# Performance work log

Hardware: AMD Instinct MI355X
Metric: run time of the kernel (lower is better)

Reference implementation:

```python
import math
import jax, jax.numpy as jnp
from jax import lax
import numpy as np

D_MODEL = 1024
BATCH = 8
SEQ = 8192
DEPTH = 1

GRID_W = 64
CTX_LEN = 256
DA_HEADS = 8
DA_DH = 64
DA_DV = 2 * DA_DH
Q_BLOCK = 128
GLA_HEADS = 4
GLA_DK = D_MODEL // (2 * GLA_HEADS)
GLA_DV = D_MODEL // GLA_HEADS
GLA_GATE_RANK = 16
GLA_GATE_NORM = 16.0
GLA_CHUNK = 64
D_FF = 4 * D_MODEL
ROPE_THETA = 10000.0
ROPE_AXIS_DIM = DA_DH // 2
N_BRANCH = 2
N_MOD = 6
EPS = 1e-6
IN_WIDTHS = (DA_HEADS * 2 * DA_DH,
             DA_HEADS * 2 * DA_DH,
             DA_HEADS * DA_DV,
             GLA_HEADS * GLA_DK,
             GLA_HEADS * GLA_DK,
             GLA_HEADS * GLA_DV,
             2 * GLA_GATE_RANK,
             GLA_HEADS * GLA_DV,
             N_BRANCH * D_MODEL)
D_IN = sum(IN_WIDTHS)


def rms_norm(x, gain):
    xf = x.astype(jnp.float32)
    y = xf * lax.rsqrt(jnp.mean(xf * xf, axis=-1, keepdims=True) + EPS)
    return (y * gain.astype(jnp.float32)).astype(x.dtype)


def modulate(x, shift, scale):
    return x * (1.0 + scale) + shift


def axial_angles(T):
    rows = T // GRID_W
    r, col = jnp.meshgrid(jnp.arange(rows), jnp.arange(GRID_W), indexing='ij')
    inv = ROPE_THETA ** (-jnp.arange(0, ROPE_AXIS_DIM, 2, dtype=jnp.float32) / ROPE_AXIS_DIM)
    ang_r = r.reshape(-1, 1).astype(jnp.float32) * inv
    ang_c = col.reshape(-1, 1).astype(jnp.float32) * inv
    return ang_r, ang_c


def rotate_half_pairs(x, ang):
    cos = jnp.cos(ang)[:, None, None, :].astype(x.dtype)
    sin = jnp.sin(ang)[:, None, None, :].astype(x.dtype)
    x1, x2 = jnp.split(x, 2, axis=-1)
    return jnp.concatenate([x1 * cos - x2 * sin, x2 * cos + x1 * sin], axis=-1)


def axial_rope(x, ang_r, ang_c):
    return jnp.concatenate([rotate_half_pairs(x[..., :ROPE_AXIS_DIM], ang_r),
                            rotate_half_pairs(x[..., ROPE_AXIS_DIM:], ang_c)], axis=-1)


def diff_attend(q, k, v, lam):
    B, Tq = q.shape[:2]
    nblk = Tq // Q_BLOCK
    qb = q.reshape(B, nblk, Q_BLOCK, DA_HEADS, 2, DA_DH).swapaxes(0, 1)
    scale = DA_DH ** -0.5

    def block(qi):
        s = jnp.einsum('bqhcd,bkhcd->bhcqk', qi, k).astype(jnp.float32) * scale
        p = jax.nn.softmax(s, axis=-1)
        p = p[:, :, 0] - lam * p[:, :, 1]
        return jnp.einsum('bhqk,bkhe->bqhe', p.astype(v.dtype), v)

    o = lax.map(block, qb)
    return o.swapaxes(0, 1).reshape(B, Tq, DA_HEADS, DA_DV)


def gla_chunk_scan(q, k, v, g, state):
    B, H, T, _ = q.shape
    dv = v.shape[-1]
    n = T // GLA_CHUNK

    def chunks(a):
        return jnp.moveaxis(a.astype(jnp.float32).reshape(B, H, n, GLA_CHUNK, a.shape[-1]), 2, 0)

    tri = jnp.tril(jnp.ones((GLA_CHUNK, GLA_CHUNK), dtype=bool))[:, :, None]

    def step(S, inp):
        qc, kc, vc, gc = inp
        b = jnp.cumsum(gc, axis=2)
        o_inter = jnp.einsum('bhik,bhkv->bhiv', qc * jnp.exp(b), S)
        diff = b[:, :, :, None, :] - b[:, :, None, :, :]
        decay = jnp.where(tri, jnp.exp(jnp.where(tri, diff, 0.0)), 0.0)
        A = jnp.einsum('bhik,bhjk,bhijk->bhij', qc, kc, decay)
        o_intra = jnp.einsum('bhij,bhjv->bhiv', A, vc)
        b_last = b[:, :, -1:]
        S = jnp.exp(b_last)[:, :, 0, :, None] * S + jnp.einsum(
            'bhjk,bhjv->bhkv', kc * jnp.exp(b_last - b), vc)
        return S, o_inter + o_intra

    S, o = lax.scan(step, state.astype(jnp.float32), (chunks(q), chunks(k), chunks(v), chunks(g)))
    return jnp.moveaxis(o, 0, 2).reshape(B, H, T, dv), S


def gla_final_state(k, v, g):
    b = jnp.cumsum(g.astype(jnp.float32), axis=2)
    w = jnp.exp(b[:, :, -1:] - b)
    return jnp.einsum('bhtk,bhtv->bhkv', k.astype(jnp.float32) * w, v.astype(jnp.float32))


def flip_t(a):
    return jnp.flip(a, axis=2)


def gla_bidir(q, k, v, g_f, g_b, S_f, S_b):
    o_f, _ = gla_chunk_scan(q, k, v, g_f, S_f)
    o_b, _ = gla_chunk_scan(flip_t(q), flip_t(k), flip_t(v), flip_t(g_b), S_b)
    return o_f + flip_t(o_b)


def project(h, w_in, w_gate_up, b_gate_up):
    B, T = h.shape[:2]
    parts = jnp.split(h @ w_in, np.cumsum(IN_WIDTHS)[:-1].tolist(), axis=-1)
    da_q, da_k, da_v, gq, gk, gv, g_low, g_out, merge = parts
    da_q = da_q.reshape(B, T, DA_HEADS, 2, DA_DH)
    da_k = da_k.reshape(B, T, DA_HEADS, 2, DA_DH)
    da_v = da_v.reshape(B, T, DA_HEADS, DA_DV)

    def heads(a, d):
        return a.reshape(B, T, GLA_HEADS, d).transpose(0, 2, 1, 3)

    gq = heads(gq, GLA_DK) * (GLA_DK ** -0.5)
    gk = heads(gk, GLA_DK)
    gv = heads(gv, GLA_DV)
    gate = jnp.einsum('btzr,zrk->btzk', g_low.reshape(B, T, 2, GLA_GATE_RANK), w_gate_up) + b_gate_up
    gate = jax.nn.log_sigmoid(gate.astype(jnp.float32)) / GLA_GATE_NORM
    g_f = heads(gate[:, :, 0], GLA_DK)
    g_b = heads(gate[:, :, 1], GLA_DK)
    return da_q, da_k, da_v, gq, gk, gv, g_f, g_b, g_out, merge


def finish_and_merge(o_da, o_gla, g_out, merge, p, lam_init):
    B, T = o_da.shape[:2]
    y_da = (rms_norm(o_da, p['da_head_norm']) * (1.0 - lam_init)).reshape(B, T, DA_HEADS * DA_DV)
    o_gla = jnp.swapaxes(o_gla, 1, 2).astype(g_out.dtype)
    y_gla = (rms_norm(o_gla, p['gla_head_norm'])
             * jax.nn.silu(g_out.reshape(B, T, GLA_HEADS, GLA_DV))).reshape(B, T, GLA_HEADS * GLA_DV)
    gates = jax.nn.sigmoid(merge).reshape(B, T, N_BRANCH, D_MODEL)
    y = gates[:, :, 0] * (y_da @ p['w_branch_da']) + gates[:, :, 1] * (y_gla @ p['w_branch_gla'])
    return y @ p['w_out']


def sq_relu_mlp(h, w_ff1, w_ff2):
    return jnp.square(jax.nn.relu(h @ w_ff1)) @ w_ff2


def trunk_layer(x, ctx, mod_lat, mod_ctx, p, layer_idx, update_ctx):
    T = x.shape[1]
    lam_init = 0.8 - 0.6 * math.exp(-0.3 * layer_idx)
    f32 = jnp.float32
    lam = (jnp.exp(jnp.sum(p['lambda_q1'].astype(f32) * p['lambda_k1'].astype(f32)))
           - jnp.exp(jnp.sum(p['lambda_q2'].astype(f32) * p['lambda_k2'].astype(f32))) + lam_init)
    sh1, sc1, gt1, sh2, sc2, gt2 = jnp.split(mod_lat, N_MOD, axis=-1)
    csh1, csc1, cgt1, csh2, csc2, cgt2 = jnp.split(mod_ctx, N_MOD, axis=-1)

    h = modulate(rms_norm(x, p['pre_norm1']), sh1, sc1)
    hc = modulate(rms_norm(ctx, p['pre_norm1']), csh1, csc1)
    da_q, da_k, da_v, gq, gk, gv, g_f, g_b, g_out, merge = project(h, p['w_in'], p['w_gate_up'], p['b_gate_up'])
    cda_q, cda_k, cda_v, cgq, cgk, cgv, cg_f, cg_b, cg_out, cmerge = project(hc, p['w_in'], p['w_gate_up'], p['b_gate_up'])

    ang_r, ang_c = axial_angles(T)
    q_lat = axial_rope(da_q, ang_r, ang_c)
    k_lat = axial_rope(da_k, ang_r, ang_c)
    k_all = jnp.concatenate([k_lat, cda_k], axis=1)
    v_all = jnp.concatenate([da_v, cda_v], axis=1)
    o_da = diff_attend(q_lat, k_all, v_all, lam)

    S_f = gla_final_state(cgk, cgv, cg_f)
    S_b = gla_final_state(flip_t(cgk), flip_t(cgv), flip_t(cg_b))
    o_gla = gla_bidir(gq, gk, gv, g_f, g_b, S_f, S_b)

    y = finish_and_merge(o_da, o_gla, g_out, merge, p, lam_init)
    x_new = x + gt1 * rms_norm(y, p['post_norm1'])

    h2 = modulate(rms_norm(x_new, p['pre_norm2']), sh2, sc2)
    x_new = x_new + gt2 * rms_norm(sq_relu_mlp(h2, p['w_ff1'], p['w_ff2']), p['post_norm2'])

    if update_ctx:
        o_da_c = diff_attend(cda_q, cda_k, cda_v, lam)
        zero_state = jnp.zeros_like(S_f)
        o_gla_c = gla_bidir(cgq, cgk, cgv, cg_f, cg_b, zero_state, zero_state)
        yc = finish_and_merge(o_da_c, o_gla_c, cg_out, cmerge, p, lam_init)
        ctx = ctx + cgt1 * rms_norm(yc, p['post_norm1'])
        hc2 = modulate(rms_norm(ctx, p['pre_norm2']), csh2, csc2)
        ctx = ctx + cgt2 * rms_norm(sq_relu_mlp(hc2, p['w_ff1'], p['w_ff2']), p['post_norm2'])
    return x_new, ctx


def setup_inputs(seed: int = 0) -> dict:
    key = jax.random.key(seed)
    ks = jax.random.split(key, 26)
    D = D_MODEL
    nrm = jax.random.normal
    f32 = jnp.float32

    def gain(k, d):
        return 1.0 + 0.05 * nrm(k, (DEPTH, d), f32)

    return {
        'x': nrm(ks[0], (BATCH, SEQ, D), f32),
        'c': nrm(ks[1], (BATCH, D), f32),
        'ctx': nrm(ks[2], (BATCH, CTX_LEN, D), f32),
        'c_ctx': nrm(ks[3], (D,), f32),
        'w_mod': nrm(ks[4], (DEPTH, D, N_MOD * D), f32) * (0.5 * D ** -0.5),
        'b_mod': 0.01 * nrm(ks[5], (DEPTH, N_MOD * D), f32),
        'pre_norm1': gain(ks[6], D),
        'w_in': nrm(ks[7], (DEPTH, D, D_IN), f32) * D ** -0.5,
        'w_gate_up': nrm(ks[8], (DEPTH, 2, GLA_GATE_RANK, GLA_HEADS * GLA_DK), f32) * GLA_GATE_RANK ** -0.5,
        'b_gate_up': 0.1 * nrm(ks[9], (DEPTH, 2, GLA_HEADS * GLA_DK), f32),
        'lambda_q1': 0.1 * nrm(ks[10], (DEPTH, DA_DH), f32),
        'lambda_k1': 0.1 * nrm(ks[11], (DEPTH, DA_DH), f32),
        'lambda_q2': 0.1 * nrm(ks[12], (DEPTH, DA_DH), f32),
        'lambda_k2': 0.1 * nrm(ks[13], (DEPTH, DA_DH), f32),
        'da_head_norm': gain(ks[14], DA_DV),
        'gla_head_norm': gain(ks[15], GLA_DV),
        'w_branch_da': nrm(ks[16], (DEPTH, DA_HEADS * DA_DV, D), f32) * (DA_HEADS * DA_DV) ** -0.5,
        'w_branch_gla': nrm(ks[17], (DEPTH, GLA_HEADS * GLA_DV, D), f32) * (GLA_HEADS * GLA_DV) ** -0.5,
        'w_out': nrm(ks[18], (DEPTH, D, D), f32) * D ** -0.5,
        'post_norm1': gain(ks[19], D),
        'pre_norm2': gain(ks[20], D),
        'w_ff1': nrm(ks[21], (DEPTH, D, D_FF), f32) * D ** -0.5,
        'w_ff2': nrm(ks[22], (DEPTH, D_FF, D), f32) * D_FF ** -0.5,
        'post_norm2': gain(ks[23], D),
    }


def reference(x, c, ctx, c_ctx, w_mod, b_mod, pre_norm1, w_in, w_gate_up, b_gate_up,
              lambda_q1, lambda_k1, lambda_q2, lambda_k2, da_head_norm, gla_head_norm,
              w_branch_da, w_branch_gla, w_out, post_norm1, pre_norm2, w_ff1, w_ff2, post_norm2):
    for layer in range(DEPTH):
        mod_lat = (jax.nn.silu(c) @ w_mod[layer] + b_mod[layer])[:, None, :]
        mod_ctx = (jax.nn.silu(c_ctx) @ w_mod[layer] + b_mod[layer])[None, None, :]
        p = {
            'pre_norm1': pre_norm1[layer], 'w_in': w_in[layer],
            'w_gate_up': w_gate_up[layer], 'b_gate_up': b_gate_up[layer],
            'lambda_q1': lambda_q1[layer], 'lambda_k1': lambda_k1[layer],
            'lambda_q2': lambda_q2[layer], 'lambda_k2': lambda_k2[layer],
            'da_head_norm': da_head_norm[layer], 'gla_head_norm': gla_head_norm[layer],
            'w_branch_da': w_branch_da[layer], 'w_branch_gla': w_branch_gla[layer],
            'w_out': w_out[layer], 'post_norm1': post_norm1[layer],
            'pre_norm2': pre_norm2[layer], 'w_ff1': w_ff1[layer], 'w_ff2': w_ff2[layer],
            'post_norm2': post_norm2[layer],
        }
        x, ctx = trunk_layer(x, ctx, mod_lat, mod_ctx, p, layer, layer + 1 < DEPTH)
    return x
```

## Files before the change

kernel.hip:

```cpp
#include <hip/hip_runtime.h>
#include <hip/hip_cooperative_groups.h>
#include <cstdio>
namespace cg = cooperative_groups;

typedef unsigned short bf16_t;
typedef short bf16x8 __attribute__((ext_vector_type(8)));
typedef float f32x16 __attribute__((ext_vector_type(16)));
typedef float f32x4 __attribute__((ext_vector_type(4)));
typedef float f32x2 __attribute__((ext_vector_type(2)));
typedef __bf16 bf2_t __attribute__((ext_vector_type(2)));
typedef _Float16 h4_t __attribute__((ext_vector_type(4)));

#define DI __device__ __forceinline__
#define MFMA32(a, b, c) __builtin_amdgcn_mfma_f32_32x32x16_bf16((a), (b), (c), 0, 0, 0)

constexpr int NT = 512;
constexpr int TLAT = 8192, NB = 8, NLAT = 65536, NROW = 67584, TKV = 8448;
constexpr float EPS = 1e-6f;
constexpr size_t MiB = 1048576;
constexpr size_t OFF_WIN = 0;
constexpr size_t OFF_WDA = OFF_WIN + 8448ull * 1024 * 2;
constexpr size_t OFF_WGLA = OFF_WDA + 2 * MiB;
constexpr size_t OFF_WOUT = OFF_WGLA + 2 * MiB;
constexpr size_t OFF_WFF1 = OFF_WOUT + 2 * MiB;
constexpr size_t OFF_WFF2 = OFF_WFF1 + 8 * MiB;
constexpr size_t OFF_MODP = OFF_WFF2 + 8 * MiB;
constexpr size_t OFF_ROPE = OFF_MODP + 16ull * 9 * 6144 * 4;
constexpr size_t OFF_GLOW = OFF_ROPE + 16384;
constexpr size_t OFF_KMAX = OFF_GLOW + 67584ull * 32 * 4;
constexpr size_t OFF_BAR = OFF_KMAX + 1024;
constexpr size_t R_H = 64 * MiB;
constexpr size_t R_Q = R_H + 132 * MiB;
constexpr size_t R_K = R_Q + 128 * MiB;
constexpr size_t R_VT = R_K + 132 * MiB;
constexpr size_t R_GQ = R_VT + 132 * MiB;
constexpr size_t R_GK = R_GQ + 64 * MiB;
constexpr size_t R_GVT = R_GK + 66 * MiB;
constexpr size_t R_SG = R_GVT + 132 * MiB;
constexpr size_t WS_END = R_SG + 128 * MiB;
static_assert(OFF_BAR + 1024 <= R_H, "small region overflow");
static_assert(WS_END <= 1024 * MiB, "workspace overflow");
constexpr size_t R_BF = R_Q;
constexpr size_t R_BB = R_Q + 66 * MiB;
constexpr size_t R_OF = R_K + 4 * MiB;
constexpr size_t R_OB = R_VT;
constexpr size_t R_YGLA = R_SG;
constexpr size_t R_Y = R_GVT;
constexpr size_t R_Y2 = R_SG;
constexpr size_t R_H2 = R_H;
constexpr size_t R_U = R_Q;
constexpr size_t R_Y3 = R_GVT;

struct Params {
    const float *x, *c, *ctx, *c_ctx, *w_mod, *b_mod, *pre_norm1, *w_in, *w_gate_up, *b_gate_up;
    const float *lq1, *lk1, *lq2, *lk2, *da_hn, *gla_hn, *w_bda, *w_bgla, *w_out, *post_norm1, *pre_norm2, *w_ff1, *w_ff2, *post_norm2;
    float* out;
    char* ws;
};

DI unsigned pk2(float a, float b) { f32x2 v = {a, b}; bf2_t r = __builtin_convertvector(v, bf2_t); return __builtin_bit_cast(unsigned, r); }
DI bf16_t bf1(float a) { __bf16 r = (__bf16)a; return __builtin_bit_cast(unsigned short, r); }
DI float bflo(unsigned v) { return __uint_as_float(v << 16); }
DI float bfhi(unsigned v) { return __uint_as_float(v & 0xffff0000u); }
// ... 7 lines not shown

template <int MODE>
DI void repack(const float* __restrict__ src, int K, int Nsrc, bf16_t* __restrict__ dst, int Nd, long gtid, long gsz) {
    const long total = (long)Nd * (K / 8);
    for (long it = gtid; it < total; it += gsz) {
        const int n = (int)(it % Nd), kc = (int)(it / Nd);
        int col = n; bool valid = true;
        if (MODE == 1) { if (n < 5120) col = n; else if (n < 8192) col = n + 32; else if (n < 8224) col = n - 8192 + 5120; else valid = false; }
        float v[8];
#pragma unroll
        for (int j = 0; j < 8; ++j) v[j] = valid ? src[(size_t)(kc * 8 + j) * Nsrc + col] : 0.f;
        uint4 o; o.x = pk2(v[0], v[1]); o.y = pk2(v[2], v[3]); o.z = pk2(v[4], v[5]); o.w = pk2(v[6], v[7]);
        *(uint4*)(dst + (size_t)n * K + kc * 8) = o;
    }
}

DI void sincos_acc(float a, float& s, float& c) {
    const float q = rintf(a * 0.63661977236758134f);
    float r = fmaf(-q, 1.5703125f, a); r = fmaf(-q, 4.837512969970703125e-4f, r); r = fmaf(-q, 7.54978995489188216e-8f, r);
    const float r2 = r * r;
    const float sp = r + r * r2 * (-1.6666666666e-1f + r2 * (8.3333333333e-3f + r2 * (-1.98412698e-4f + r2 * 2.7557319e-6f)));
    const float cp = 1.0f + r2 * (-0.5f + r2 * (4.16666666667e-2f + r2 * (-1.38888888889e-3f + r2 * (2.48015873e-5f + r2 * -2.75573192e-7f))));
    const int qi = ((int)q) & 3;
    s = (qi == 0) ? sp : (qi == 1) ? cp : (qi == 2) ? -sp : -cp;
    c = (qi == 0) ? cp : (qi == 1) ? -sp : (qi == 2) ? -cp : sp;
}

DI void phase_prep(const Params& p, char* smem) {
    const int tid = get_tid();
    const long gsz = (long)gridDim.x * NT, gtid = (long)blockIdx.x * NT + tid;
    char* ws = p.ws;
    repack<1>(p.w_in, 1024, 8224, (bf16_t*)(ws + OFF_WIN), 8448, gtid, gsz);
    repack<0>(p.w_bda, 1024, 1024, (bf16_t*)(ws + OFF_WDA), 1024, gtid, gsz);
    if (gtid < 256) ((float*)(ws + OFF_KMAX))[gtid] = 0.f;
    if (gtid < 2048) {
        const int pos = (int)gtid >> 4, f = (int)gtid & 15;
        const float inv = exp2f(-(float)f * (13.287712379549449f / 16.0f));
        float s, c; sincos_acc((float)pos * inv, s, c);
        float* rt = (float*)(ws + OFF_ROPE);
        rt[gtid] = c; rt[2048 + gtid] = s;
    }
    float* sil = (float*)smem;
    float* modp = (float*)(ws + OFF_MODP);
    for (int item = blockIdx.x; item < 192; item += gridDim.x) {
        const int cb = item % 12, ks = item / 12;
        __syncthreads();
        for (int i = tid; i < 9 * 64; i += NT) {
            const int r = i >> 6, kk = i & 63;
            const float v = (r < 8) ? p.c[r * 1024 + ks * 64 + kk] : p.c_ctx[ks * 64 + kk];
            sil[i] = v * sigmoidf_(v);
        }
        __syncthreads();
        const int n = cb * 512 + tid;
        float acc[9];
#pragma unroll
        for (int r = 0; r < 9; ++r) acc[r] = 0.f;
        for (int kk = 0; kk < 64; ++kk) {
            const float w = p.w_mod[(size_t)(ks * 64 + kk) * 6144 + n];
#pragma unroll
            for (int r = 0; r < 9; ++r) acc[r] = fmaf(sil[r * 64 + kk], w, acc[r]);
        }
#pragma unroll
        for (int r = 0; r < 9; ++r) modp[(size_t)(ks * 9 + r) * 6144 + n] = acc[r];
    }
}

DI void load_mod(const Params& p, int r, int which, float* dst) {
// ... 111 lines not shown
        LDB8(B0, 1, 0); SCHED8; LDA8(At, 1, 0); STAGE_A(0, 1, t + 2);
        WAIT_L(8); BAR8; WAIT_L(0); MMA8(0, 0, At, B0); BAR8; SCHED8;
        LDB8(B1, 1, 1); STAGE_B(1, 0, t + 3);
        BAR8; WAIT_L(0); MMA8(0, 1, At, B1); BAR8;
        LDA8(At, 1, 1); STAGE_A(1, 0, t + 3);
        BAR8; WAIT_L(0); MMA8(1, 0, At, B0); BAR8; SCHED8;
        STAGE_B(1, 1, t + 3);
        WAIT_V(6); BAR8; MMA8(1, 1, At, B1); BAR8;
    }
    {
        LDB8(B0, 0, 0); LDA8(At, 0, 0); STAGE_A(1, 1, nt - 1);
        BAR8; WAIT_L(0); MMA8(0, 0, At, B0); BAR8;
        LDB8(B1, 0, 1); BAR8; WAIT_L(0); MMA8(0, 1, At, B1); BAR8;
        LDA8(At, 0, 1); WAIT_V(4); BAR8; WAIT_L(0); MMA8(1, 0, At, B0); MMA8(1, 1, At, B1); BAR8;
    }
    {
        LDB8(B0, 1, 0); LDA8(At, 1, 0); WAIT_V(2); BAR8; WAIT_L(0); MMA8(0, 0, At, B0); BAR8;
        LDB8(B1, 1, 1); WAIT_V(0); BAR8; WAIT_L(0); MMA8(0, 1, At, B1); BAR8;
        LDA8(At, 1, 1); BAR8; WAIT_L(0); MMA8(1, 0, At, B0); MMA8(1, 1, At, B1); BAR8;
    }
    if (wr == 0) BAR8;
#undef SA8
#undef SB8
#undef STAGE_A
#undef STAGE_B
#undef LDA8
#undef LDB8
#undef MMA8
#undef WAIT_V
#undef WAIT_L
#undef BAR8
#undef SCHED8
    const int tid2 = get_tid(), wr2 = (tid2 >> 6) >> 2, wc2 = (tid2 >> 6) & 3, fr2 = tid2 & 15, fq2 = (tid2 & 63) >> 4;
#pragma unroll
    for (int ai = 0; ai < 2; ++ai)
#pragma unroll
        for (int bj = 0; bj < 2; ++bj)
#pragma unroll
            for (int m = 0; m < 4; ++m) {
                if constexpr (SWAP) {
#pragma unroll
                    for (int n = 0; n < 2; ++n) epi.vt(m0 + ai * 128 + wr2 * 64 + m * 16 + 4 * fq2, n0 + bj * 128 + wc2 * 32 + n * 16 + fr2, acc[ai][bj][m][n]);
                } else epi(m0 + ai * 128 + wr2 * 64 + m * 16 + fr2, n0 + bj * 128 + wc2 * 32, acc[ai][bj][m], fq2);
                if (m & 1) asm volatile("" ::: "memory");
            }
}

DI void tile_map(int id, int MT, int NTl, int& mt, int& nt) {
    const int x = id & 7, local = id >> 3, mtx = MT >> 3;
    const int full = mtx >> 2, per = 4 * NTl;
    int patch = local / per, wv = local - patch * per, pm = 4;
    if (patch >= full) { patch = full; wv = local - full * per; pm = mtx - full * 4; }
    const int mo = wv % pm; nt = wv / pm;
    mt = (patch * 4 + mo) * 8 + x;
}

DI void tile_map_in(int id, int& mt, int& nt) {
    if (id < 8448) { tile_map(id, 256, 33, mt, nt); return; }
    const int id2 = id - 8448, k = id2 >> 3;
    mt = 256 + (id2 & 7);
    nt = k < 8 ? 4 + k : k < 10 ? 14 + (k - 8) : k < 14 ? 16 + (k - 10) : 32;
}
template <bool VSWAP, class Epi>
DI void gemm_phase_ex(const bf16_t* A, int lda, const bf16_t* B, int ldb, int K, int MT, int NTl, char* smem, Epi& epi, int bid, int nblk) {
    const int total = VSWAP ? 8448 + 120 : MT * NTl;
    bool first = true;
    for (int id = bid; id < total; id += nblk) {
        int mt, nt, mt2 = 0, nt2 = 0;
        if (VSWAP) tile_map_in(id, mt, nt); else tile_map(id, MT, NTl, mt, nt);
        const bool has_next = id + nblk < total;
        if (has_next) { if (VSWAP) tile_map_in(id + nblk, mt2, nt2); else tile_map(id + nblk, MT, NTl, mt2, nt2); }
        if constexpr (VSWAP) { if (Epi::is_vt(nt)) { gemm_tile<true>(A, lda, B, ldb, K, mt * 256, nt * 256, first, has_next, mt2 * 256, nt2 * 256, smem, epi); first = false; continue; } }
        gemm_tile<false>(A, lda, B, ldb, K, mt * 256, nt * 256, first, has_next, mt2 * 256, nt2 * 256, smem, epi);
        first = false;
    }
}
template <class Epi>
DI void gemm_phase(const bf16_t* A, int lda, const bf16_t* B, int ldb, int K, int MT, int NTl, char* smem, Epi& epi) {
    gemm_phase_ex<false>(A, lda, B, ldb, K, MT, NTl, smem, epi, blockIdx.x, gridDim.x);
}

DI float xhalf_max(float v) {
    typedef unsigned u32x2 __attribute__((ext_vector_type(2)));
    const unsigned u = __float_as_uint(v);
    const u32x2 r = __builtin_amdgcn_permlane32_swap(u, u, false, false);
    return fmaxf(__uint_as_float(r[0]), __uint_as_float(r[1]));
}
DI float xhalf_sum(float v) {
    typedef unsigned u32x2 __attribute__((ext_vector_type(2)));
    const unsigned u = __float_as_uint(v);
    const u32x2 r = __builtin_amdgcn_permlane32_swap(u, u, false, false);
    return __uint_as_float(r[0]) + __uint_as_float(r[1]);
}
template <class Epi>
DI void gemm_panel(const bf16_t* A, int lda, const bf16_t* B, int ldb, int K, int panel, int NTl, char* smem, Epi& epi) {
    for (int nt = 0; nt < NTl; ++nt)
        gemm_tile<false>(A, lda, B, ldb, K, panel * 256, nt * 256, nt == 0, nt + 1 < NTl, panel * 256, (nt + 1) * 256, smem, epi);
}

DI float quad_sum(float v) { v += __shfl_xor(v, 16); v += __shfl_xor(v, 32); return v; }
struct EpiIn {
    bf16_t *Q, *Kk, *Vt, *gq, *gk, *gvT, *sg, *mg; float* glow; const float* rope; float* kmax;
    static DI bool is_vt(int nt) { return (nt >= 8 && nt < 12) || (nt >= 16 && nt < 20); }
    DI void vt(int row0, int col, const f32x4& v) const {
        int b, t;
        if (row0 < NLAT) { b = row0 >> 13; t = row0 & 8191; } else { const int r2 = row0 - NLAT; b = r2 >> 8; t = TLAT + (r2 & 255); }
        bf16_t* dst;
        if (col < 3072) { const int c = col - 2048; dst = Vt + (size_t)((b * 8 + (c >> 7)) * 128 + (c & 127)) * TKV + t; }
        else { const int c = col - 4096; dst = gvT + (size_t)((b * 4 + (c >> 8)) * 256 + (c & 255)) * TKV + t; }
        uint2 u; u.x = pk2(v[0], v[1]); u.y = pk2(v[2], v[3]);
        *(uint2*)dst = u;
    }
    DI void operator()(int row, int cb, const f32x4 (&v)[2], int q) const {
        if (cb >= 8224) return;
        const bool lat = row < NLAT;
        int b, t;
        if (lat) { b = row >> 13; t = row & 8191; } else { const int r2 = row - NLAT; b = r2 >> 8; t = TLAT + (r2 & 255); }
        if (cb < 2048) {
            const bool isq = cb < 1024;
            if (isq && !lat) return;
            const int c = cb & 1023, head = c >> 7, comp = (c >> 6) & 1, half = (c >> 5) & 1;
            f32x4 o[2];
            if (lat) {
                const int pos = half ? (t & 63) : (t >> 6);
                const f32x4 c4 = *(const f32x4*)(rope + pos * 16 + 4 * q), s4 = *(const f32x4*)(rope + 2048 + pos * 16 + 4 * q);
#pragma unroll
                for (int j = 0; j < 4; ++j) {
                    const float x1 = v[0][j], x2 = v[1][j];
                    o[0][j] = x1 * c4[j] - x2 * s4[j];
                    o[1][j] = x2 * c4[j] + x1 * s4[j];
                }
            } else { o[0] = v[0]; o[1] = v[1]; }
            if (!isq) {
                float ssq = 0.f;
#pragma unroll
                for (int j = 0; j < 4; ++j) ssq += o[0][j] * o[0][j] + o[1][j] * o[1][j];
                ssq = quad_sum(ssq);
#pragma unroll
                for (int of = 8; of >= 1; of >>= 1) ssq = fmaxf(ssq, __shfl_xor(ssq, of));
                if ((threadIdx.x & 63) == 0) atomicMax((unsigned*)(kmax + ((b * 8 + head) * 2 + comp) * 2 + half), __float_as_uint(ssq));
            }
            const float scl = isq ? 0.125f * 1.4426950408889634f : 1.0f;
            bf16_t* dst = (isq ? Q + ((size_t)((b * 8 + head) * 2 + comp) * TLAT + t) * 64 : Kk + ((size_t)((b * 8 + head) * 2 + comp) * TKV + t) * 64) + 32 * half;
#pragma unroll
            for (int n = 0; n < 2; ++n) {
                uint2 u; u.x = pk2(o[n][0] * scl, o[n][1] * scl); u.y = pk2(o[n][2] * scl, o[n][3] * scl);
                *(uint2*)(dst + 16 * n + 4 * q) = u;
            }
        } else if (cb < 3072) {
        } else if (cb < 4096) {
            const bool isq = cb < 3584;
            if (isq && !lat) return;
            const int c = (cb - 3072) & 511;
            const float scl = isq ? 0.08838834764831845f : 1.0f;
            bf16_t* dst = (isq ? gq : gk) + (size_t)row * 512 + c;
#pragma unroll
            for (int n = 0; n < 2; ++n) {
                uint2 u; u.x = pk2(v[n][0] * scl, v[n][1] * scl); u.y = pk2(v[n][2] * scl, v[n][3] * scl);
                *(uint2*)(dst + 16 * n + 4 * q) = u;
            }
        } else if (cb < 5120) {
        } else if (cb < 6144) {
            if (!lat) return;
            bf16_t* dst = sg + (size_t)row * 1024 + (cb - 5120);
#pragma unroll
            for (int n = 0; n < 2; ++n) {
                float s[4];
#pragma unroll
                for (int j = 0; j < 4; ++j) { const float xx = v[n][j]; s[j] = xx * sigmoidf_(xx); }
                uint2 u; u.x = pk2(s[0], s[1]); u.y = pk2(s[2], s[3]);
                *(uint2*)(dst + 16 * n + 4 * q) = u;
            }
        } else if (cb < 8192) {
            if (!lat) return;
            bf16_t* dst = mg + (size_t)row * 2048 + (cb - 6144);
#pragma unroll
            for (int n = 0; n < 2; ++n) {
                uint2 u; u.x = pk2(sigmoidf_(v[n][0]), sigmoidf_(v[n][1])); u.y = pk2(sigmoidf_(v[n][2]), sigmoidf_(v[n][3]));
                *(uint2*)(dst + 16 * n + 4 * q) = u;
            }
        } else {
            float* dst = glow + (size_t)row * 32;
#pragma unroll
            for (int n = 0; n < 2; ++n) *(f32x4*)(dst + 16 * n + 4 * q) = v[n];
        }
    }
};

struct EpiGate0 {
    bf16_t* mg;
    DI void operator()(int row, int cb, const f32x4 (&v)[2], int q) const {
#pragma unroll
        for (int n = 0; n < 2; ++n) {
            const int col = cb + 16 * n + 4 * q;
            const uint2 m = *(const uint2*)(mg + (size_t)row * 2048 + col);
            uint2 u; u.x = pk2(v[n][0] * bflo(m.x), v[n][1] * bfhi(m.x)); u.y = pk2(v[n][2] * bflo(m.y), v[n][3] * bfhi(m.y));
            *(uint2*)(mg + (size_t)row * 2048 + col) = u;
        }
    }
};
struct EpiGate1 {
    bf16_t* Y; const bf16_t* mg;
    DI void operator()(int row, int cb, const f32x4 (&v)[2], int q) const {
#pragma unroll
        for (int n = 0; n < 2; ++n) {
            const int col = cb + 16 * n + 4 * q;
            const uint2 m = *(const uint2*)(mg + (size_t)row * 2048 + 1024 + col);
            const uint2 pr = *(const uint2*)(mg + (size_t)row * 2048 + col);
            uint2 u; u.x = pk2(bflo(pr.x) + v[n][0] * bflo(m.x), bfhi(pr.x) + v[n][1] * bfhi(m.x));
            u.y = pk2(bflo(pr.y) + v[n][2] * bflo(m.y), bfhi(pr.y) + v[n][3] * bfhi(m.y));
            *(uint2*)(Y + (size_t)row * 1024 + col) = u;
        }
    }
};
template <int ACT>
struct EpiStore {
    bf16_t* O; int ldo;
    DI void operator()(int row, int cb, const f32x4 (&v)[2], int q) const {
#pragma unroll
        for (int n = 0; n < 2; ++n) {
            float s[4];
#pragma unroll
            for (int j = 0; j < 4; ++j) { float xx = v[n][j]; if (ACT == 1) { xx = fmaxf(xx, 0.f); xx = xx * xx; } s[j] = xx; }
            uint2 u; u.x = pk2(s[0], s[1]); u.y = pk2(s[2], s[3]);
            *(uint2*)(O + (size_t)row * ldo + cb + 16 * n + 4 * q) = u;
        }
    }
};

DI float quad_max(float v) { v = fmaxf(v, __shfl_xor(v, 16)); v = fmaxf(v, __shfl_xor(v, 32)); return v; }
DI bf16x8 pack8(const f32x4& a, const f32x4& b) {
    typedef unsigned u32x4 __attribute__((ext_vector_type(4)));
    const u32x4 u = {pk2(a[0], a[1]), pk2(a[2], a[3]), pk2(b[0], b[1]), pk2(b[2], b[3])};
    return __builtin_bit_cast(bf16x8, u);
}

template <bool FAST>
DI void attn_kloop(char* smem, char* sdst, const bf16_t* gk0, const bf16_t* gk1, const bf16_t* gv, bool first, bool has_next, const bf16_t* ngk0, const bf16_t* ngk1, const bf16_t* ngv,
                   int comp, int krow0, int ksw, int l15, int qd, const bf16x8 (&qf)[2][2], f32x4 (&O)[2][8], float (&m)[2], float (&l)[2]) {
#define ATT_STAGE_P(pk0, pk1, pv, buf, kt_) do { _Pragma("unroll") for (int jj = 0; jj < 2; ++jj) { \
            GLDS16(pk0 + (size_t)((kt_) * 128 + 64 * jj) * 64, sdst + (buf) * 65536 + jj * 8192); \
            GLDS16(pk1 + (size_t)((kt_) * 128 + 64 * jj) * 64, sdst + (buf) * 65536 + 16384 + jj * 8192); } \
            _Pragma("unroll") for (int jj = 0; jj < 4; ++jj) GLDS16(pv + (size_t)(32 * jj) * TKV + (kt_) * 128, sdst + (buf) * 65536 + 32768 + jj * 8192); } while (0)
#define ATT_STAGE(buf, kt_) ATT_STAGE_P(gk0, gk1, gv, buf, kt_)
#define KFRAG(sub_, t_, kd_) (*(const bf16x8*)(skc + (32 * (sub_) + krow0 + 4 * (t_)) * 128 + (((4 * (kd_) + qd) ^ ksw) << 4)))
#define VFRAG(sub_, dt_) (*(const bf16x8*)(sb + 32768 + (16 * (dt_) + l15) * 256 + (((4 * (sub_) + qd) ^ l15) << 4)))
    if (first) {
        ATT_STAGE(0, 0);
        asm volatile("s_waitcnt vmcnt(0)" ::: "memory");
        __syncthreads();
    }
    const bool late = (threadIdx.x >> 8) != 0;
    f32x4 sinit[2], Ls[2];
#pragma unroll
    for (int qt = 0; qt < 2; ++qt) { const float v0 = FAST ? -m[qt] : 0.f; sinit[qt] = (f32x4){v0, v0, v0, v0}; Ls[qt] = (f32x4){0.f, 0.f, 0.f, 0.f}; }
    constexpr int NKT = TKV / 128;
    for (int kt = 0; kt < NKT; ++kt) {
        const int cur = kt & 1;
// ... 94 lines not shown
        }
        if (!(FAST && late)) { asm volatile("s_waitcnt vmcnt(0) lgkmcnt(0)" ::: "memory"); __builtin_amdgcn_s_barrier(); asm volatile("" ::: "memory"); }
    }
#undef ATT_STAGE
#undef ATT_STAGE_P
#undef KFRAG
#undef VFRAG
    if (FAST) { l[0] = Ls[0][0]; l[1] = Ls[1][0]; }
    else { l[0] = quad_sum(l[0]); l[1] = quad_sum(l[1]); }
}

DI void phase_attn(const Params& p, char* smem) {
    const int tid = get_tid(), lane = tid & 63, w = tid >> 6, l15 = lane & 15, qd = lane >> 4;
    const int g = w >> 1, comp = w & 1;
    const bf16_t* Q = (const bf16_t*)(p.ws + R_Q);
    const bf16_t* Kk = (const bf16_t*)(p.ws + R_K);
    const bf16_t* Vt = (const bf16_t*)(p.ws + R_VT);
    const float* kmax = (const float*)(p.ws + OFF_KMAX);
    bf16_t* YDA = (bf16_t*)(p.ws + R_H);
    float d1 = 0.f, d2 = 0.f;
    for (int i = 0; i < 64; ++i) { d1 += p.lq1[i] * p.lk1[i]; d2 += p.lq2[i] * p.lk2[i]; }
    const float lam = __expf(d1) - __expf(d2) + 0.2f;
    const int krs = 8 * w + (lane >> 3), kcs = (lane & 7) ^ (((lane >> 4) & 1) | ((w & 3) << 1));
    const int vrs = 4 * w + (lane >> 4), vcs = (lane & 15) ^ ((4 * w + (lane >> 4)) & 15);
    const int krow0 = 8 * (l15 >> 2) + (l15 & 3);
    const int ksw = ((l15 >> 1) & 1) | (((l15 >> 2) & 3) << 1);
    float* xbuf = (float*)(smem + 65536) + g * 4096;
    char* sdst = smem + w * 1024;
    for (int id = blockIdx.x; id < 4096; id += gridDim.x) {
        const int x = id & 7, j = id >> 3, bh = (j >> 6) * 8 + x, qti = j & 63;
        const int b = bh >> 3, h = bh & 7;
        bf16x8 qf[2][2];
        float mb[2];
        const float kb = sqrtf(kmax[(bh * 2 + comp) * 2] + kmax[(bh * 2 + comp) * 2 + 1]);
#pragma unroll
        for (int qt = 0; qt < 2; ++qt) {
            const bf16_t* qp = Q + ((size_t)(bh * 2 + comp) * TLAT + qti * 128 + g * 32 + 16 * qt + l15) * 64 + qd * 8;
            qf[qt][0] = *(const bf16x8*)qp; qf[qt][1] = *(const bf16x8*)(qp + 32);
            float qn = 0.f;
#pragma unroll
            for (int kd = 0; kd < 2; ++kd)
#pragma unroll
                for (int e = 0; e < 8; ++e) { const float qv = __uint_as_float(((unsigned)(unsigned short)qf[qt][kd][e]) << 16); qn += qv * qv; }
            qn = quad_sum(qn);
            mb[qt] = sqrtf(qn) * kb * 1.01f + 1e-3f;
        }
        const bf16_t* gk0 = Kk + ((size_t)(bh * 2 + 0) * TKV + krs) * 64 + kcs * 8;
        const bf16_t* gk1 = gk0 + (size_t)TKV * 64;
        const bf16_t* gv = Vt + ((size_t)bh * 128 + vrs) * TKV + vcs * 8;
        const bool first = id == (int)blockIdx.x, has_next = id + (int)gridDim.x < 4096;
        const int nid = has_next ? id + gridDim.x : id, nbh = ((nid >> 3) >> 6) * 8 + (nid & 7);
        const bf16_t* ngk0 = Kk + ((size_t)(nbh * 2 + 0) * TKV + krs) * 64 + kcs * 8;
        const bf16_t* ngk1 = ngk0 + (size_t)TKV * 64;
        const bf16_t* ngv = Vt + ((size_t)nbh * 128 + vrs) * TKV + vcs * 8;
        f32x4 O[2][8];
#pragma unroll
        for (int qt = 0; qt < 2; ++qt)
#pragma unroll
            for (int d = 0; d < 8; ++d) O[qt][d] = (f32x4){0.f, 0.f, 0.f, 0.f};
        float m[2], l[2] = {0.f, 0.f};
        const int slow = __syncthreads_or(!(mb[0] <= 60.0f && mb[1] <= 60.0f));
        if (!slow) { m[0] = mb[0]; m[1] = mb[1]; attn_kloop<true>(smem, sdst, gk0, gk1, gv, first, has_next, ngk0, ngk1, ngv, comp, krow0, ksw, l15, qd, qf, O, m, l); }
        else { m[0] = -INFINITY; m[1] = -INFINITY; attn_kloop<false>(smem, sdst, gk0, gk1, gv, first, has_next, ngk0, ngk1, ngv, comp, krow0, ksw, l15, qd, qf, O, m, l); }
        if (comp == 1) {
#pragma unroll
            for (int qt = 0; qt < 2; ++qt) {
                const float i1 = lam / l[qt];
// ... 322 lines not shown
                const f32x4 g = *(const f32x4*)(pn + col), gt = *(const f32x4*)(md + col);
#pragma unroll
                for (int e = 0; e < 4; ++e) { xn[q][4 * j + e] = xv[q][j][e] + gt[e] * (y[q][4 * j + e] * rs * g[e]); s2[q] += xn[q][4 * j + e] * xn[q][4 * j + e]; }
                f32x4 ov = {xn[q][4 * j], xn[q][4 * j + 1], xn[q][4 * j + 2], xn[q][4 * j + 3]};
                *(f32x4*)(p.out + (size_t)rows[q] * 1024 + col) = ov;
            }
        }
        if (MODE == 0) {
            s2[0] = wave_sum(s2[0]); s2[1] = wave_sum(s2[1]);
#pragma unroll
            for (int q = 0; q < 2; ++q) {
                const float rs2 = rsqrtf(s2[q] * (1.0f / 1024.0f) + EPS);
#pragma unroll
                for (int j = 0; j < 4; ++j) {
                    const int col = lane * 4 + 256 * j;
                    const f32x4 g = *(const f32x4*)(p.pre_norm2 + col), sh = *(const f32x4*)(md + 1024 + col), sc = *(const f32x4*)(md + 2048 + col);
                    float o[4];
#pragma unroll
                    for (int e = 0; e < 4; ++e) o[e] = xn[q][4 * j + e] * rs2 * g[e] * (1.f + sc[e]) + sh[e];
                    uint2 u; u.x = pk2(o[0], o[1]); u.y = pk2(o[2], o[3]);
                    *(uint2*)(H2 + (size_t)rows[q] * 1024 + col) = u;
                }
            }
        }
    }
}

DI void gsync(unsigned* bar, unsigned k) {
    __syncthreads();
    const unsigned epoch = k * gridDim.x;
    if (threadIdx.x == 0) {
        __threadfence();
        atomicAdd(bar, 1u);
        while (__hip_atomic_load(bar, __ATOMIC_RELAXED, __HIP_MEMORY_SCOPE_AGENT) < epoch) __builtin_amdgcn_s_sleep(1);
        __threadfence();
    }
    __syncthreads();
}

__global__ void __launch_bounds__(NT) fwd_megakernel(Params p) {
    __shared__ __attribute__((aligned(16))) char smem[131072 + 16384];
    cg::grid_group grid = cg::this_grid();
    char* ws = p.ws;
    unsigned* bar = (unsigned*)(ws + OFF_BAR);
    phase_prep(p, smem);
    grid.sync();
    phase_h(p, smem);
    gsync(bar, 1u);
    {
        EpiIn e; e.Q = (bf16_t*)(ws + R_Q); e.Kk = (bf16_t*)(ws + R_K); e.Vt = (bf16_t*)(ws + R_VT); e.gq = (bf16_t*)(ws + R_GQ); e.gk = (bf16_t*)(ws + R_GK);
        e.gvT = (bf16_t*)(ws + R_GVT); e.sg = (bf16_t*)(ws + R_SG); e.mg = (bf16_t*)p.out; e.glow = (float*)(ws + OFF_GLOW); e.kmax = (float*)(ws + OFF_KMAX);
        {
            const f32x4* src = (const f32x4*)(ws + OFF_ROPE); f32x4* dst = (f32x4*)(smem + 131072);
            for (int i = threadIdx.x; i < 1024; i += NT) dst[i] = src[i];
            __syncthreads();
            e.rope = (const float*)(smem + 131072);
        }
        gemm_phase_ex<true>((const bf16_t*)(ws + R_H), 1024, (const bf16_t*)(ws + OFF_WIN), 1024, 1024, 264, 33, smem, e, blockIdx.x, gridDim.x);
    }
    gsync(bar, 2u);
    phase_attn(p, smem);
    gsync(bar, 3u);
    phase_gate(p, smem);
    gsync(bar, 4u);
    const bool split = gridDim.x >= 192;
    const int nscan = split ? 128 : (int)gridDim.x, oth0 = split ? 128 : 0, noth = (int)gridDim.x - oth0;
    if ((int)blockIdx.x < nscan) { for (int unit = blockIdx.x; unit < 128; unit += nscan) { __syncthreads(); phase_gla(p, smem, unit); } }
    if ((int)blockIdx.x >= oth0) {
        EpiGate0 e0; e0.mg = (bf16_t*)p.out;
        gemm_phase_ex<false>((const bf16_t*)(ws + R_H), 1024, (const bf16_t*)(ws + OFF_WDA), 1024, 1024, 256, 4, smem, e0, blockIdx.x - oth0, noth);
        const long gsz2 = (long)noth * NT, gtid2 = (long)(blockIdx.x - oth0) * NT + get_tid();
        repack<0>(p.w_bgla, 1024, 1024, (bf16_t*)(ws + OFF_WGLA), 1024, gtid2, gsz2);
        repack<0>(p.w_out, 1024, 1024, (bf16_t*)(ws + OFF_WOUT), 1024, gtid2, gsz2);
        repack<0>(p.w_ff1, 1024, 4096, (bf16_t*)(ws + OFF_WFF1), 4096, gtid2, gsz2);
        repack<0>(p.w_ff2, 4096, 1024, (bf16_t*)(ws + OFF_WFF2), 1024, gtid2, gsz2);
    }
    gsync(bar, 5u);
    for (int panel = blockIdx.x; panel < 256; panel += gridDim.x) phase_combine(p, panel);
    gsync(bar, 6u);
    { EpiGate1 e1; e1.Y = (bf16_t*)(ws + R_Y); e1.mg = (const bf16_t*)p.out;
      gemm_phase((const bf16_t*)(ws + R_YGLA), 1024, (const bf16_t*)(ws + OFF_WGLA), 1024, 1024, 256, 4, smem, e1); }
    gsync(bar, 7u);
    { EpiStore<0> e; e.O = (bf16_t*)(ws + R_Y2); e.ldo = 1024;
      gemm_phase((const bf16_t*)(ws + R_Y), 1024, (const bf16_t*)(ws + OFF_WOUT), 1024, 1024, 256, 4, smem, e); }
// ... 35 lines not shown
```

Before: 7.684 ms.

## Stage GEMM epilogue through LDS for coalesced 16-byte stores, batch kmax atomics

The GEMM epilogue now writes each 128x128 sub-tile of bf16 results into shared memory, then reads it back so each thread issues full 16-byte row stores. The old path did scattered 8-byte stores, and transposed stores for the V outputs. Epilogue functors are split into xform (elementwise math), addr64/addrT (destination address) and flush. K-norm max atomics are accumulated per thread and issued once per tile, and the kmax slots are padded to separate cache lines to reduce contention. The change also lengthens the grid-barrier sleep, and adds two extra block-wide syncs per sub-tile plus a shared-memory round trip.

```diff
diff --git a/kernel.hip b/kernel.hip
--- a/kernel.hip
+++ b/kernel.hip
@@ -28,7 +28,8 @@
 constexpr size_t OFF_ROPE = OFF_MODP + 16ull * 9 * 6144 * 4;
 constexpr size_t OFF_GLOW = OFF_ROPE + 16384;
 constexpr size_t OFF_KMAX = OFF_GLOW + 67584ull * 32 * 4;
-constexpr size_t OFF_BAR = OFF_KMAX + 1024;
+constexpr int KMS = 32;
+constexpr size_t OFF_BAR = OFF_KMAX + 256 * KMS * 4;
 constexpr size_t R_H = 64 * MiB;
 constexpr size_t R_Q = R_H + 132 * MiB;
 constexpr size_t R_K = R_Q + 128 * MiB;
@@ -102,7 +103,7 @@
     char* ws = p.ws;
     repack<1>(p.w_in, 1024, 8224, (bf16_t*)(ws + OFF_WIN), 8448, gtid, gsz);
     repack<0>(p.w_bda, 1024, 1024, (bf16_t*)(ws + OFF_WDA), 1024, gtid, gsz);
-    if (gtid < 256) ((float*)(ws + OFF_KMAX))[gtid] = 0.f;
+    if (gtid < 256) ((float*)(ws + OFF_KMAX))[gtid * KMS] = 0.f;
     if (gtid < 2048) {
         const int pos = (int)gtid >> 4, f = (int)gtid & 15;
         const float inv = exp2f(-(float)f * (13.287712379549449f / 16.0f));
@@ -280,18 +281,44 @@
 #undef BAR8
 #undef SCHED8
     const int tid2 = get_tid(), wr2 = (tid2 >> 6) >> 2, wc2 = (tid2 >> 6) & 3, fr2 = tid2 & 15, fq2 = (tid2 & 63) >> 4;
+    if constexpr (!SWAP) epi.begin();
 #pragma unroll
     for (int ai = 0; ai < 2; ++ai)
 #pragma unroll
-        for (int bj = 0; bj < 2; ++bj)
+        for (int bj = 0; bj < 2; ++bj) {
 #pragma unroll
             for (int m = 0; m < 4; ++m) {
                 if constexpr (SWAP) {
 #pragma unroll
-                    for (int n = 0; n < 2; ++n) epi.vt(m0 + ai * 128 + wr2 * 64 + m * 16 + 4 * fq2, n0 + bj * 128 + wc2 * 32 + n * 16 + fr2, acc[ai][bj][m][n]);
-                } else epi(m0 + ai * 128 + wr2 * 64 + m * 16 + fr2, n0 + bj * 128 + wc2 * 32, acc[ai][bj][m], fq2);
+                    for (int n = 0; n < 2; ++n) {
+                        const f32x4 v = acc[ai][bj][m][n];
+                        uint2 u; u.x = pk2(v[0], v[1]); u.y = pk2(v[2], v[3]);
+                        *(uint2*)(smem + (wc2 * 32 + n * 16 + fr2) * 272 + (wr2 * 64 + m * 16 + 4 * fq2) * 2) = u;
+                    }
+                } else {
+                    epi.xform(m0 + ai * 128 + wr2 * 64 + m * 16 + fr2, n0 + bj * 128 + wc2 * 32, acc[ai][bj][m], fq2);
+#pragma unroll
+                    for (int n = 0; n < 2; ++n) {
+                        const f32x4 v = acc[ai][bj][m][n];
+                        uint2 u; u.x = pk2(v[0], v[1]); u.y = pk2(v[2], v[3]);
+                        *(uint2*)(smem + (wr2 * 64 + m * 16 + fr2) * 272 + (wc2 * 32 + n * 16 + 4 * fq2) * 2) = u;
+                    }
+                }
                 if (m & 1) asm volatile("" ::: "memory");
             }
+            __syncthreads();
+#pragma unroll
+            for (int i = 0; i < 4; ++i) {
+                const int c = tid2 + NT * i, r = c >> 4, c16 = c & 15;
+                const uint4 d = *(const uint4*)(smem + r * 272 + c16 * 16);
+                bf16_t* dst;
+                if constexpr (SWAP) dst = epi.addrT(n0 + bj * 128 + r, m0 + ai * 128 + (c16 >> 3) * 64);
+                else dst = epi.addr64(m0 + ai * 128 + r, n0 + bj * 128 + (c16 >> 3) * 64);
+                if (dst) *(uint4*)(dst + (c16 & 7) * 8) = d;
+            }
+            __syncthreads();
+        }
+    if constexpr (!SWAP) epi.flush(m0, n0, wc2);
 }
 
 DI void tile_map(int id, int MT, int NTl, int& mt, int& nt) {
@@ -349,17 +376,45 @@
 DI float quad_sum(float v) { v += __shfl_xor(v, 16); v += __shfl_xor(v, 32); return v; }
 struct EpiIn {
     bf16_t *Q, *Kk, *Vt, *gq, *gk, *gvT, *sg, *mg; float* glow; const float* rope; float* kmax;
+    float kacc0, kacc1;
     static DI bool is_vt(int nt) { return (nt >= 8 && nt < 12) || (nt >= 16 && nt < 20); }
-    DI void vt(int row0, int col, const f32x4& v) const {
+    DI bf16_t* addrT(int col, int row64) const {
         int b, t;
-        if (row0 < NLAT) { b = row0 >> 13; t = row0 & 8191; } else { const int r2 = row0 - NLAT; b = r2 >> 8; t = TLAT + (r2 & 255); }
-        bf16_t* dst;
-        if (col < 3072) { const int c = col - 2048; dst = Vt + (size_t)((b * 8 + (c >> 7)) * 128 + (c & 127)) * TKV + t; }
-        else { const int c = col - 4096; dst = gvT + (size_t)((b * 4 + (c >> 8)) * 256 + (c & 255)) * TKV + t; }
-        uint2 u; u.x = pk2(v[0], v[1]); u.y = pk2(v[2], v[3]);
-        *(uint2*)dst = u;
-    }
-    DI void operator()(int row, int cb, const f32x4 (&v)[2], int q) const {
+        if (row64 < NLAT) { b = row64 >> 13; t = row64 & 8191; } else { const int r2 = row64 - NLAT; b = r2 >> 8; t = TLAT + (r2 & 255); }
+        if (col < 3072) { const int c = col - 2048; return Vt + (size_t)((b * 8 + (c >> 7)) * 128 + (c & 127)) * TKV + t; }
+        const int c = col - 4096; return gvT + (size_t)((b * 4 + (c >> 8)) * 256 + (c & 255)) * TKV + t;
+    }
+    DI bf16_t* addr64(int row, int col64) const {
+        const bool lat = row < NLAT;
+        int b, t;
+        if (lat) { b = row >> 13; t = row & 8191; } else { const int r2 = row - NLAT; b = r2 >> 8; t = TLAT + (r2 & 255); }
+        if (col64 < 2048) {
+            const bool isq = col64 < 1024;
+            if (isq && !lat) return nullptr;
+            const int c = col64 & 1023, head = c >> 7, comp = (c >> 6) & 1;
+            return isq ? Q + ((size_t)((b * 8 + head) * 2 + comp) * TLAT + t) * 64 : Kk + ((size_t)((b * 8 + head) * 2 + comp) * TKV + t) * 64;
+        }
+        if (col64 < 3072) return nullptr;
+        if (col64 < 4096) { const bool isq = col64 < 3584; if (isq && !lat) return nullptr; return (isq ? gq : gk) + (size_t)row * 512 + ((col64 - 3072) & 511); }
+        if (col64 < 5120) return nullptr;
+        if (col64 < 6144) return lat ? sg + (size_t)row * 1024 + (col64 - 5120) : nullptr;
+        if (col64 < 8192) return lat ? mg + (size_t)row * 2048 + (col64 - 6144) : nullptr;
+        return nullptr;
+    }
+    DI void flush(int m0, int n0, int wc) {
+        if (n0 < 1024 || n0 >= 2048) return;
+        const int b = m0 < NLAT ? (m0 >> 13) : ((m0 - NLAT) >> 8);
+#pragma unroll
+        for (int bj = 0; bj < 2; ++bj) {
+            float v = bj ? kacc1 : kacc0;
+#pragma unroll
+            for (int of = 8; of >= 1; of >>= 1) v = fmaxf(v, __shfl_xor(v, of));
+            const int c = (n0 + bj * 128 + wc * 32) & 1023, head = c >> 7, comp = (c >> 6) & 1, half = (c >> 5) & 1;
+            if ((threadIdx.x & 63) == 0) atomicMax((unsigned*)(kmax + (((b * 8 + head) * 2 + comp) * 2 + half) * KMS), __float_as_uint(v));
+        }
+    }
+    DI void begin() { kacc0 = 0.f; kacc1 = 0.f; }
+    DI void xform(int row, int cb, f32x4 (&v)[2], int q) {
         if (cb >= 8224) return;
         const bool lat = row < NLAT;
         int b, t;
@@ -384,49 +439,33 @@
 #pragma unroll
                 for (int j = 0; j < 4; ++j) ssq += o[0][j] * o[0][j] + o[1][j] * o[1][j];
                 ssq = quad_sum(ssq);
-#pragma unroll
-                for (int of = 8; of >= 1; of >>= 1) ssq = fmaxf(ssq, __shfl_xor(ssq, of));
-                if ((threadIdx.x & 63) == 0) atomicMax((unsigned*)(kmax + ((b * 8 + head) * 2 + comp) * 2 + half), __float_as_uint(ssq));
+                if ((cb >> 7) & 1) kacc1 = fmaxf(kacc1, ssq); else kacc0 = fmaxf(kacc0, ssq);
             }
             const float scl = isq ? 0.125f * 1.4426950408889634f : 1.0f;
-            bf16_t* dst = (isq ? Q + ((size_t)((b * 8 + head) * 2 + comp) * TLAT + t) * 64 : Kk + ((size_t)((b * 8 + head) * 2 + comp) * TKV + t) * 64) + 32 * half;
-#pragma unroll
-            for (int n = 0; n < 2; ++n) {
-                uint2 u; u.x = pk2(o[n][0] * scl, o[n][1] * scl); u.y = pk2(o[n][2] * scl, o[n][3] * scl);
-                *(uint2*)(dst + 16 * n + 4 * q) = u;
-            }
+#pragma unroll
+            for (int n = 0; n < 2; ++n) v[n] = o[n] * scl;
         } else if (cb < 3072) {
         } else if (cb < 4096) {
             const bool isq = cb < 3584;
             if (isq && !lat) return;
             const int c = (cb - 3072) & 511;
             const float scl = isq ? 0.08838834764831845f : 1.0f;
-            bf16_t* dst = (isq ? gq : gk) + (size_t)row * 512 + c;
-#pragma unroll
-            for (int n = 0; n < 2; ++n) {
-                uint2 u; u.x = pk2(v[n][0] * scl, v[n][1] * scl); u.y = pk2(v[n][2] * scl, v[n][3] * scl);
-                *(uint2*)(dst + 16 * n + 4 * q) = u;
-            }
+            (void)c;
+#pragma unroll
+            for (int n = 0; n < 2; ++n) v[n] = v[n] * scl;
         } else if (cb < 5120) {
         } else if (cb < 6144) {
             if (!lat) return;
-            bf16_t* dst = sg + (size_t)row * 1024 + (cb - 5120);
-#pragma unroll
-            for (int n = 0; n < 2; ++n) {
-                float s[4];
-#pragma unroll
-                for (int j = 0; j < 4; ++j) { const float xx = v[n][j]; s[j] = xx * sigmoidf_(xx); }
-                uint2 u; u.x = pk2(s[0], s[1]); u.y = pk2(s[2], s[3]);
-                *(uint2*)(dst + 16 * n + 4 * q) = u;
-            }
+#pragma unroll
+            for (int n = 0; n < 2; ++n)
+#pragma unroll
+                for (int j = 0; j < 4; ++j) { const float xx = v[n][j]; v[n][j] = xx * sigmoidf_(xx); }
         } else if (cb < 8192) {
             if (!lat) return;
-            bf16_t* dst = mg + (size_t)row * 2048 + (cb - 6144);
-#pragma unroll
-            for (int n = 0; n < 2; ++n) {
-                uint2 u; u.x = pk2(sigmoidf_(v[n][0]), sigmoidf_(v[n][1])); u.y = pk2(sigmoidf_(v[n][2]), sigmoidf_(v[n][3]));
-                *(uint2*)(dst + 16 * n + 4 * q) = u;
-            }
+#pragma unroll
+            for (int n = 0; n < 2; ++n)
+#pragma unroll
+                for (int j = 0; j < 4; ++j) v[n][j] = sigmoidf_(v[n][j]);
         } else {
             float* dst = glow + (size_t)row * 32;
 #pragma unroll
@@ -437,41 +476,46 @@
 
 struct EpiGate0 {
     bf16_t* mg;
-    DI void operator()(int row, int cb, const f32x4 (&v)[2], int q) const {
+    DI void flush(int, int, int) {}
+    DI void begin() {}
+    DI bf16_t* addr64(int row, int col64) const { return mg + (size_t)row * 2048 + col64; }
+    DI void xform(int row, int cb, f32x4 (&v)[2], int q) const {
 #pragma unroll
         for (int n = 0; n < 2; ++n) {
             const int col = cb + 16 * n + 4 * q;
             const uint2 m = *(const uint2*)(mg + (size_t)row * 2048 + col);
-            uint2 u; u.x = pk2(v[n][0] * bflo(m.x), v[n][1] * bfhi(m.x)); u.y = pk2(v[n][2] * bflo(m.y), v[n][3] * bfhi(m.y));
-            *(uint2*)(mg + (size_t)row * 2048 + col) = u;
+            v[n][0] *= bflo(m.x); v[n][1] *= bfhi(m.x); v[n][2] *= bflo(m.y); v[n][3] *= bfhi(m.y);
         }
     }
 };
 struct EpiGate1 {
     bf16_t* Y; const bf16_t* mg;
-    DI void operator()(int row, int cb, const f32x4 (&v)[2], int q) const {
+    DI void flush(int, int, int) {}
+    DI void begin() {}
+    DI bf16_t* addr64(int row, int col64) const { return Y + (size_t)row * 1024 + col64; }
+    DI void xform(int row, int cb, f32x4 (&v)[2], int q) const {
 #pragma unroll
         for (int n = 0; n < 2; ++n) {
             const int col = cb + 16 * n + 4 * q;
             const uint2 m = *(const uint2*)(mg + (size_t)row * 2048 + 1024 + col);
             const uint2 pr = *(const uint2*)(mg + (size_t)row * 2048 + col);
-            uint2 u; u.x = pk2(bflo(pr.x) + v[n][0] * bflo(m.x), bfhi(pr.x) + v[n][1] * bfhi(m.x));
-            u.y = pk2(bflo(pr.y) + v[n][2] * bflo(m.y), bfhi(pr.y) + v[n][3] * bfhi(m.y));
-            *(uint2*)(Y + (size_t)row * 1024 + col) = u;
+            v[n][0] = bflo(pr.x) + v[n][0] * bflo(m.x); v[n][1] = bfhi(pr.x) + v[n][1] * bfhi(m.x);
+            v[n][2] = bflo(pr.y) + v[n][2] * bflo(m.y); v[n][3] = bfhi(pr.y) + v[n][3] * bfhi(m.y);
         }
     }
 };
 template <int ACT>
 struct EpiStore {
     bf16_t* O; int ldo;
-    DI void operator()(int row, int cb, const f32x4 (&v)[2], int q) const {
-#pragma unroll
-        for (int n = 0; n < 2; ++n) {
-            float s[4];
-#pragma unroll
-            for (int j = 0; j < 4; ++j) { float xx = v[n][j]; if (ACT == 1) { xx = fmaxf(xx, 0.f); xx = xx * xx; } s[j] = xx; }
-            uint2 u; u.x = pk2(s[0], s[1]); u.y = pk2(s[2], s[3]);
-            *(uint2*)(O + (size_t)row * ldo + cb + 16 * n + 4 * q) = u;
+    DI void flush(int, int, int) {}
+    DI void begin() {}
+    DI bf16_t* addr64(int row, int col64) const { return O + (size_t)row * ldo + col64; }
+    DI void xform(int row, int cb, f32x4 (&v)[2], int q) const {
+        if (ACT == 1) {
+#pragma unroll
+            for (int n = 0; n < 2; ++n)
+#pragma unroll
+                for (int j = 0; j < 4; ++j) { const float xx = fmaxf(v[n][j], 0.f); v[n][j] = xx * xx; }
         }
     }
 };
@@ -632,7 +676,7 @@
         const int b = bh >> 3, h = bh & 7;
         bf16x8 qf[2][2];
         float mb[2];
-        const float kb = sqrtf(kmax[(bh * 2 + comp) * 2] + kmax[(bh * 2 + comp) * 2 + 1]);
+        const float kb = sqrtf(kmax[((bh * 2 + comp) * 2) * KMS] + kmax[((bh * 2 + comp) * 2 + 1) * KMS]);
 #pragma unroll
         for (int qt = 0; qt < 2; ++qt) {
             const bf16_t* qp = Q + ((size_t)(bh * 2 + comp) * TLAT + qti * 128 + g * 32 + 16 * qt + l15) * 64 + qd * 8;
@@ -1021,7 +1065,7 @@
     if (threadIdx.x == 0) {
         __threadfence();
         atomicAdd(bar, 1u);
-        while (__hip_atomic_load(bar, __ATOMIC_RELAXED, __HIP_MEMORY_SCOPE_AGENT) < epoch) __builtin_amdgcn_s_sleep(1);
+        while (__hip_atomic_load(bar, __ATOMIC_RELAXED, __HIP_MEMORY_SCOPE_AGENT) < epoch) __builtin_amdgcn_s_sleep(16);
         __threadfence();
     }
     __syncthreads();
@@ -1038,7 +1082,7 @@
     gsync(bar, 1u);
     {
         EpiIn e; e.Q = (bf16_t*)(ws + R_Q); e.Kk = (bf16_t*)(ws + R_K); e.Vt = (bf16_t*)(ws + R_VT); e.gq = (bf16_t*)(ws + R_GQ); e.gk = (bf16_t*)(ws + R_GK);
-        e.gvT = (bf16_t*)(ws + R_GVT); e.sg = (bf16_t*)(ws + R_SG); e.mg = (bf16_t*)p.out; e.glow = (float*)(ws + OFF_GLOW); e.kmax = (float*)(ws + OFF_KMAX);
+        e.gvT = (bf16_t*)(ws + R_GVT); e.sg = (bf16_t*)(ws + R_SG); e.mg = (bf16_t*)p.out; e.glow = (float*)(ws + OFF_GLOW); e.kmax = (float*)(ws + OFF_KMAX); e.kacc0 = 0.f; e.kacc1 = 0.f;
         {
             const f32x4* src = (const f32x4*)(ws + OFF_ROPE); f32x4* dst = (f32x4*)(smem + 131072);
             for (int i = threadIdx.x; i < 1024; i += NT) dst[i] = src[i];
```

Result: no change. 7.547 ms (-1.8%).
